# Performance work log

Hardware: AMD Instinct MI355X
Metric: run time of the kernel (lower is better)

The kernel has to match this reference:

```python
import jax, jax.numpy as jnp
from jax import lax
import numpy as np

D_MODEL = 1024
BATCH = 32
SEQ = 256
DEPTH = 4
DEC_BATCH = 8
DEC_SEQ = 2048
PAST_LEN = 256

GRID_W = 64
HEAD_DIM = 64
CONV_CH = D_MODEL // 4
CONV_K = 31
ATTN_W = (D_MODEL - CONV_CH) // 2
GQA_HEADS = ATTN_W // HEAD_DIM
GQA_KV_HEADS = GQA_HEADS // 3
GQA_GROUP = GQA_HEADS // GQA_KV_HEADS
NA_HEADS = ATTN_W // HEAD_DIM
D_FF = 4 * D_MODEL
NA_WIN_R = 8
NA_WIN_C = 16
NA_CB = 16
NA_KC = NA_CB + NA_WIN_C
Q_BLOCK = 128
ROPE_THETA = 10000.0
EPS = 1e-6
NEG_INF = -1e30


def _rms(x, g):
    xf = x.astype(jnp.float32)
    y = xf * lax.rsqrt(jnp.mean(xf * xf, axis=-1, keepdims=True) + EPS)
    return (y * g.astype(jnp.float32)).astype(x.dtype)


def _layer_norm(x, g, b):
    xf = x.astype(jnp.float32)
    mu = jnp.mean(xf, axis=-1, keepdims=True)
    var = jnp.mean(jnp.square(xf - mu), axis=-1, keepdims=True)
    y = (xf - mu) * lax.rsqrt(var + EPS)
    return (y * g.astype(jnp.float32) + b.astype(jnp.float32)).astype(x.dtype)


def _modulation(cvec, w, b):
    m = (jax.nn.silu(cvec) @ w + b)[:, None, :]
    return jnp.split(m, 6, axis=-1)


def _axial_rope(x):
    n = x.shape[1]
    t = jnp.arange(n)
    positions = ((t // GRID_W).astype(jnp.float32), (t % GRID_W).astype(jnp.float32))
    half = HEAD_DIM // 2
    quarter = half // 2
    inv = 1.0 / (ROPE_THETA ** (jnp.arange(quarter, dtype=jnp.float32) * 2.0 / half))
    xf = x.astype(jnp.float32)
    parts = []
    for axis_i, p in enumerate(positions):
        seg = xf[..., axis_i * half:(axis_i + 1) * half]
        ang = p[:, None] * inv[None, :]
        cos = jnp.cos(ang)[None, :, None, :]
        sin = jnp.sin(ang)[None, :, None, :]
        s1, s2 = seg[..., :quarter], seg[..., quarter:]
        parts.append(s1 * cos - s2 * sin)
        parts.append(s2 * cos + s1 * sin)
    return jnp.concatenate(parts, axis=-1).astype(x.dtype)


def _blocked_attention(q, k, v):
    B, Lq, Hkv, G, Dh = q.shape
    nb = Lq // Q_BLOCK
    qb = jnp.moveaxis(q.reshape(B, nb, Q_BLOCK, Hkv, G, Dh), 1, 0)
    scale = Dh ** -0.5

    def one(qblk):
        s = jnp.einsum('bqhgd,bkhd->bhgqk', qblk, k, preferred_element_type=jnp.float32) * scale
        p = jax.nn.softmax(s, axis=-1).astype(v.dtype)
        return jnp.einsum('bhgqk,bkhd->bqhgd', p, v)

    out = lax.map(one, qb)
    return jnp.moveaxis(out, 0, 1).reshape(B, Lq, Hkv * G * Dh)


def _neighborhood_attention(q, k, v, kc, vc, rpb):
    B, S, H, Dh = q.shape
    rows = S // GRID_W
    wr = min(NA_WIN_R, rows)
    ncb = GRID_W // NA_CB
    qg = q.reshape(B, rows, ncb, NA_CB, H, Dh)
    kg = k.reshape(B, rows, GRID_W, H, Dh)
    vg = v.reshape(B, rows, GRID_W, H, Dh)
    m = np.arange(ncb)
    qcols = m[:, None] * NA_CB + np.arange(NA_CB)[None, :]
    kb = np.clip(m * NA_CB - NA_WIN_C // 2, 0, GRID_W - NA_KC)
    kcols = kb[:, None] + np.arange(NA_KC)[None, :]
    cs = np.clip(qcols - NA_WIN_C // 2, 0, GRID_W - NA_WIN_C)
    col_mask = (kcols[:, None, :] >= cs[..., None]) & (kcols[:, None, :] < cs[..., None] + NA_WIN_C)
    col_off = np.clip(kcols[:, None, :] - qcols[..., None] + NA_WIN_C - 1, 0, 2 * NA_WIN_C - 2)
    col_bias = rpb.astype(jnp.float32)[:, :, col_off]
    scale = Dh ** -0.5

    def one_row(r):
        rs = jnp.clip(r - wr // 2, 0, rows - wr)
        kr = lax.dynamic_slice_in_dim(kg, rs, wr, axis=1)[:, :, kcols]
        vr = lax.dynamic_slice_in_dim(vg, rs, wr, axis=1)[:, :, kcols]
        qr = lax.dynamic_index_in_dim(qg, r, axis=1, keepdims=False)
        row_off = rs + jnp.arange(wr) - r + NA_WIN_R - 1
        bias = jnp.take(col_bias, row_off, axis=1).transpose(0, 2, 3, 1, 4)
        s_loc = jnp.einsum('bmqhd,bamkhd->bhmqak', qr, kr, preferred_element_type=jnp.float32) * scale + bias[None]
        s_loc = jnp.where(col_mask[None, None, :, :, None, :], s_loc, NEG_INF)
        s_loc = s_loc.reshape(B, H, ncb, NA_CB, wr * NA_KC)
        s_ctx = jnp.einsum('bmqhd,bkhd->bhmqk', qr, kc, preferred_element_type=jnp.float32) * scale
        p = jax.nn.softmax(jnp.concatenate([s_loc, s_ctx], axis=-1), axis=-1).astype(v.dtype)
        p_loc = p[..., :wr * NA_KC].reshape(B, H, ncb, NA_CB, wr, NA_KC)
        p_ctx = p[..., wr * NA_KC:]
        return (jnp.einsum('bhmqak,bamkhd->bmqhd', p_loc, vr)
                + jnp.einsum('bhmqk,bkhd->bmqhd', p_ctx, vc))

    out = lax.map(one_row, jnp.arange(rows))
    return jnp.moveaxis(out, 0, 1).reshape(B, S, H * Dh)


def _conv_module(u, dw_w, dw_b, ln_g, ln_b):
    a, g = jnp.split(u, 2, axis=-1)
    h = a * jax.nn.sigmoid(g)
    h = lax.conv_general_dilated(h, dw_w[:, None, :], window_strides=(1,),
                                 padding=[(CONV_K // 2, CONV_K // 2)],
                                 dimension_numbers=('NWC', 'WIO', 'NWC'),
                                 feature_group_count=CONV_CH) + dw_b
    return jax.nn.silu(_layer_norm(h, ln_g, ln_b))


def _layer(x, mod, lw, ctx):
    (n1, n2, w_in, dw_w, dw_b, ln_g, ln_b, aqg, akg, nqg, nkg, rpb, w_out, w1, w2) = lw
    sh1, sc1, g1, sh2, sc2, g2 = mod
    B, L, _ = x.shape
    h = _rms(x, n1) * (1 + sc1) + sh1
    sizes = [2 * CONV_CH, GQA_HEADS * HEAD_DIM, GQA_KV_HEADS * HEAD_DIM, GQA_KV_HEADS * HEAD_DIM,
             NA_HEADS * HEAD_DIM, NA_HEADS * HEAD_DIM, NA_HEADS * HEAD_DIM]
    idx = [int(s) for s in np.cumsum(sizes)[:-1]]
    u_conv, qa, ka, va, qn, kn, vn = jnp.split(h @ w_in, idx, axis=-1)
    a_out = _conv_module(u_conv, dw_w, dw_b, ln_g, ln_b)
    qa = _rms(qa.reshape(B, L, GQA_HEADS, HEAD_DIM), aqg)
    ka = _rms(ka.reshape(B, L, GQA_KV_HEADS, HEAD_DIM), akg)
    va = va.reshape(B, L, GQA_KV_HEADS, HEAD_DIM)
    qn = _rms(qn.reshape(B, L, NA_HEADS, HEAD_DIM), nqg)
    kn = _rms(kn.reshape(B, L, NA_HEADS, HEAD_DIM), nkg)
    vn = vn.reshape(B, L, NA_HEADS, HEAD_DIM)
    if ctx is None:
        b_out = _blocked_attention(qa.reshape(B, L, GQA_KV_HEADS, GQA_GROUP, HEAD_DIM), ka, va)
        c_out = _blocked_attention(qn[:, :, :, None, :], kn, vn)
        new_ctx = (ka, va, kn, vn)
    else:
        ck_a, cv_a, ck_n, cv_n = ctx
        qa = _axial_rope(qa)
        ka = _axial_rope(ka)
        b_out = _blocked_attention(qa.reshape(B, L, GQA_KV_HEADS, GQA_GROUP, HEAD_DIM),
                                   jnp.concatenate([ka, ck_a], axis=1),
                                   jnp.concatenate([va, cv_a], axis=1))
        c_out = _neighborhood_attention(qn, kn, vn, ck_n, cv_n, rpb)
        new_ctx = None
    x = x + g1 * (jnp.concatenate([a_out, b_out, c_out], axis=-1) @ w_out)
    h = _rms(x, n2) * (1 + sc2) + sh2
    x = x + g2 * (jnp.square(jax.nn.relu(h @ w1)) @ w2)
    return x, new_ctx


def setup_inputs(seed: int = 0) -> dict:
    key = jax.random.key(seed)
    ks = jax.random.split(key, 32)
    f32 = jnp.float32
    nrm = lambda k, shape, s: jax.random.normal(k, shape, f32) * s
    D = D_MODEL
    in_w = 2 * CONV_CH + (GQA_HEADS + 2 * GQA_KV_HEADS) * HEAD_DIM + 3 * NA_HEADS * HEAD_DIM
    return {
        'x_prompt': nrm(ks[0], (BATCH, SEQ, D), 1.0),
        'x_sample': nrm(ks[1], (DEC_BATCH, DEC_SEQ, D), 1.0),
        'cache_attn_k': nrm(ks[2], (DEC_BATCH, DEPTH, PAST_LEN, GQA_KV_HEADS, HEAD_DIM), 1.0),
        'cache_attn_v': nrm(ks[3], (DEC_BATCH, DEPTH, PAST_LEN, GQA_KV_HEADS, HEAD_DIM), 1.0),
        'cache_na_k': nrm(ks[4], (DEC_BATCH, DEPTH, PAST_LEN, NA_HEADS, HEAD_DIM), 1.0),
        'cache_na_v': nrm(ks[5], (DEC_BATCH, DEPTH, PAST_LEN, NA_HEADS, HEAD_DIM), 1.0),
        'c': nrm(ks[6], (DEC_BATCH, D), 1.0),
        'c_ctx': nrm(ks[7], (D,), 1.0),
        'ada_w': nrm(ks[8], (DEPTH, D, 6 * D), 0.5 * D ** -0.5),
        'ada_b': nrm(ks[9], (DEPTH, 6 * D), 0.02),
        'norm1_g': 1.0 + nrm(ks[10], (DEPTH, D), 0.05),
        'norm2_g': 1.0 + nrm(ks[11], (DEPTH, D), 0.05),
        'w_in': nrm(ks[12], (DEPTH, D, in_w), D ** -0.5),
        'conv_dw_w': nrm(ks[13], (DEPTH, CONV_K, CONV_CH), CONV_K ** -0.5),
        'conv_dw_b': nrm(ks[14], (DEPTH, CONV_CH), 0.02),
        'conv_ln_g': 1.0 + nrm(ks[15], (DEPTH, CONV_CH), 0.05),
        'conv_ln_b': nrm(ks[16], (DEPTH, CONV_CH), 0.02),
        'attn_q_g': 1.0 + nrm(ks[17], (DEPTH, HEAD_DIM), 0.05),
        'attn_k_g': 1.0 + nrm(ks[18], (DEPTH, HEAD_DIM), 0.05),
        'na_q_g': 1.0 + nrm(ks[19], (DEPTH, HEAD_DIM), 0.05),
        'na_k_g': 1.0 + nrm(ks[20], (DEPTH, HEAD_DIM), 0.05),
        'na_rpb': nrm(ks[21], (DEPTH, NA_HEADS, 2 * NA_WIN_R - 1, 2 * NA_WIN_C - 1), 0.5),
        'w_out': nrm(ks[22], (DEPTH, D, D), D ** -0.5),
        'mlp_w1': nrm(ks[23], (DEPTH, D, D_FF), D ** -0.5),
        'mlp_w2': nrm(ks[24], (DEPTH, D_FF, D), D_FF ** -0.5),
    }


def reference(x_prompt, x_sample, cache_attn_k, cache_attn_v, cache_na_k, cache_na_v, c, c_ctx,
              ada_w, ada_b, norm1_g, norm2_g, w_in, conv_dw_w, conv_dw_b, conv_ln_g, conv_ln_b,
              attn_q_g, attn_k_g, na_q_g, na_k_g, na_rpb, w_out, mlp_w1, mlp_w2):
    xp = x_prompt
    xs = x_sample
    ak, av, nk, nv = [], [], [], []
    for l in range(DEPTH):
        lw = (norm1_g[l], norm2_g[l], w_in[l], conv_dw_w[l], conv_dw_b[l], conv_ln_g[l], conv_ln_b[l],
              attn_q_g[l], attn_k_g[l], na_q_g[l], na_k_g[l], na_rpb[l], w_out[l], mlp_w1[l], mlp_w2[l])
        mod_ctx = _modulation(c_ctx[None, :], ada_w[l], ada_b[l])
        xp, (k_a, v_a, k_n, v_n) = _layer(xp, mod_ctx, lw, None)
        ak.append(k_a)
        av.append(v_a)
        nk.append(k_n)
        nv.append(v_n)
        mod_lat = _modulation(c, ada_w[l], ada_b[l])
        ctx = (cache_attn_k[:, l], cache_attn_v[:, l], cache_na_k[:, l], cache_na_v[:, l])
        xs, _ = _layer(xs, mod_lat, lw, ctx)
    new_attn_k = jnp.stack(ak, axis=1)
    new_attn_v = jnp.stack(av, axis=1)
    new_na_k = jnp.stack(nk, axis=1)
    new_na_v = jnp.stack(nv, axis=1)
    return (xp, xs, new_attn_k, new_attn_v, new_na_k, new_na_v)
```

## Files before the change

### kernel.hip

```cpp
#include <hip/hip_runtime.h>
#include <hip/hip_cooperative_groups.h>
#include <cstdio>
#include <cstdint>
namespace cg = cooperative_groups;
namespace pg8 {
#define PG8_LAS __attribute__((address_space(3)))
typedef unsigned short bf16_t;
typedef short bf16x8 __attribute__((ext_vector_type(8)));
typedef float f32x4 __attribute__((ext_vector_type(4)));
typedef unsigned u32x4 __attribute__((ext_vector_type(4)));
constexpr int BM = 256, BK = 64, HALF = 128, HTB = HALF * BK * 2  , STAGE_BYTES = 8 * HTB, NXCD = 8, WGM = 8;

__host__ __device__ __forceinline__ int lds_byte(int r, int c) { const int st = (r >> 4) * 2 + (c >> 5), rr = r & 15, cc = c & 31, ob = rr * 64 + cc * 2; return st * 1024 + (ob ^ (((ob >> 9) & 1) << 5)); }
__host__ __device__ __forceinline__ void stage_rc(int b, int& R, int& C) { const int st = b / 1024, sb = b % 1024, swz = sb ^ (((sb >> 9) & 1) << 5); R = (st >> 1) * 16 + swz / 64; C = (st & 1) * 32 + (swz % 64) / 2; }
__host__ __device__ __forceinline__ int perm32(int rho) { const int n = rho >> 4, i = rho & 15; return 8 * (i >> 2) + 4 * n + (i & 3); }

struct Unit { int pm, pn; };
struct Gemm { const bf16_t* A; const bf16_t* Bt; int M, N, K; };

struct StaticOrder {
    int nM, nN, nwg, G, c;
    __host__ __device__ void init(int M, int N, int G_, int c_) { nM = M / BM; nN = N / BM; nwg = nM * nN; G = G_; c = c_; }
    __host__ __device__ bool next(int i, Unit& u) const {
        const long L = (long)i * G + c; if (L >= nwg) return false;
// ... 307 lines not shown
        float hv[8];
        if (t >= 0 && t < L) {
            const bf16_t* p = RAW + (size_t)(seq0 + t) * INW + c8 * 8;
            const u32x4 wa = *(const u32x4*)p, wg = *(const u32x4*)(p + 256);
            float a[8], g[8]; unpack8(wa, a); unpack8(wg, g);
#pragma unroll
            for (int e = 0; e < 8; ++e) hv[e] = a[e] * sigmoidf_(g[e]);
        } else {
#pragma unroll
            for (int e = 0; e < 8; ++e) hv[e] = 0.f;
        }
        float* d = lds + rr * 256 + c8 * 8;
        *(f32x4*)d = (f32x4){hv[0], hv[1], hv[2], hv[3]}; *(f32x4*)(d + 4) = (f32x4){hv[4], hv[5], hv[6], hv[7]};
    }
    __syncthreads();
    const int c = tid & 255, th = tid >> 8;
    float w[31];
#pragma unroll
    for (int k = 0; k < 31; ++k) w[k] = dw_w[(size_t)(l * 31 + k) * 256 + c];
    const float bias = dw_b[l * 256 + c];
    float outv[32];
#pragma unroll
    for (int ch = 0; ch < 2; ++ch) {
        float hv[46];
#pragma unroll
        for (int i = 0; i < 46; ++i) hv[i] = lds[(th * 32 + ch * 16 + i) * 256 + c];
#pragma unroll
        for (int o = 0; o < 16; ++o) {
            float s = bias;
#pragma unroll
            for (int k = 0; k < 31; ++k) s += hv[o + k] * w[k];
            outv[ch * 16 + o] = s;
        }
    }
    __syncthreads();
#pragma unroll
    for (int o = 0; o < 32; ++o) lds[(th * 32 + o) * 256 + c] = outv[o];
    __syncthreads();
    const int wave = tid >> 6, lane = tid & 63;
    const f32x4 g4 = *(const f32x4*)(ln_g + l * 256 + 4 * lane), b4 = *(const f32x4*)(ln_b + l * 256 + 4 * lane);
#pragma unroll
    for (int i = 0; i < 8; ++i) {
        const int tk = wave * 8 + i;
        const f32x4 v = *(const f32x4*)(lds + tk * 256 + 4 * lane);
        const float mean = wave_sum((v.x + v.y) + (v.z + v.w)) * (1.f / 256.f);
        const f32x4 dv = v - mean;
        const float var = wave_sum((dv.x * dv.x + dv.y * dv.y) + (dv.z * dv.z + dv.w * dv.w)) * (1.f / 256.f);
        const float rstd = rsqrtf(var + EPS);
        f32x4 y = dv * rstd * g4 + b4;
        y.x *= sigmoidf_(y.x); y.y *= sigmoidf_(y.y); y.z *= sigmoidf_(y.z); y.w *= sigmoidf_(y.w);
        u32x2 o; o.x = pk2(y.x, y.y); o.y = pk2(y.z, y.w);
        *(u32x2*)(ATT + (size_t)(row0 + tk) * D + 4 * lane) = o;
    }
    __syncthreads();
}

struct PrepP { const bf16_t* RAW; bf16_t* Q; bf16_t* K; bf16_t* VT; float* out; const float *aqg, *akg, *nqg, *nkg; };
DI void qkv_unit(int ct, int l, const PrepP& P, bf16_t* ldsv, int tid) {
    const int row0 = ct * 64;
    const bool prompt = row0 < MP;
    int seq0, L, sb;
    if (prompt) { seq0 = row0 & ~255; L = 256; sb = row0 >> 8; } else { seq0 = MP + ((row0 - MP) & ~2047); L = 2048; sb = (row0 - MP) >> 11; }
    const int t0 = row0 - seq0;
    {
    const int lane = tid & 63, wave = __builtin_amdgcn_readfirstlane(tid >> 6), half = lane >> 5;
    for (int wi = wave; wi < 40; wi += 8) {
        const int hd = wi >> 1, tok = (wi & 1) * 32 + (lane & 31);
        const int row = row0 + tok, t = t0 + tok;
        int rcol; const float* gw; bool isq;
        if (hd < 6) { rcol = 512 + 64 * hd; gw = P.aqg; isq = true; }
        else if (hd < 8) { rcol = 896 + 64 * (hd - 6); gw = P.akg; isq = false; }
        else if (hd < 14) { rcol = 1152 + 64 * (hd - 8); gw = P.nqg; isq = true; }
        else { rcol = 1536 + 64 * (hd - 14); gw = P.nkg; isq = false; }
        float v[32];
        const bf16_t* rp = P.RAW + (size_t)row * INW + rcol + 32 * half;
#pragma unroll
        for (int c = 0; c < 4; ++c) { const u32x4 wv = *(const u32x4*)(rp + 8 * c); float tmp[8]; unpack8(wv, tmp);
#pragma unroll
            for (int e2 = 0; e2 < 8; ++e2) v[8 * c + e2] = tmp[e2]; }
        float ss = 0.f;
#pragma unroll
        for (int d = 0; d < 32; ++d) ss += v[d] * v[d];
        ss += __shfl_xor(ss, 32);
        const float rstd = rsqrtf(ss * (1.f / 64.f) + EPS);
        const float* gp = gw + l * 64 + 32 * half;
#pragma unroll
        for (int c4 = 0; c4 < 8; ++c4) { const f32x4 g4 = *(const f32x4*)(gp + 4 * c4); v[4 * c4] *= rstd * g4.x; v[4 * c4 + 1] *= rstd * g4.y; v[4 * c4 + 2] *= rstd * g4.z; v[4 * c4 + 3] *= rstd * g4.w; }
        if ((!prompt) && (hd < 8)) {
            const float pos = (float)(half ? (t & 63) : (t >> 6));
#pragma unroll
            for (int j = 0; j < 16; ++j) {
                const float inv = exp2f(-(float)j * 0.8304820237218406f);
                float sn, cs; __sincosf(pos * inv, &sn, &cs);
                const float a = v[j], b = v[16 + j];
                v[j] = a * cs - b * sn; v[16 + j] = b * cs + a * sn;
            }
        }
        if (isq) {
            const int qh = (hd < 6) ? hd : 6 + (hd - 8);
            bf16_t* qp = P.Q + (prompt ? ((size_t)(sb * 12 + qh) * 8 + (t >> 5)) * 2048 : (size_t)MP * 768 + ((size_t)(sb * 12 + qh) * 64 + (t >> 5)) * 2048) + (t & 31) * 8 + half * 1024;
#pragma unroll
            for (int c = 0; c < 4; ++c) {
                u32x4 o; o.x = pk2(v[8 * c] * QSCALE, v[8 * c + 1] * QSCALE); o.y = pk2(v[8 * c + 2] * QSCALE, v[8 * c + 3] * QSCALE);
                o.z = pk2(v[8 * c + 4] * QSCALE, v[8 * c + 5] * QSCALE); o.w = pk2(v[8 * c + 6] * QSCALE, v[8 * c + 7] * QSCALE);
                *(u32x4*)(qp + c * 256) = o;
            }
        } else {
            const int kh = (hd < 8) ? (hd - 6) : 2 + (hd - 14);
            bf16_t* kp = P.K + (prompt ? ((size_t)(sb * 8 + kh) * 8 + (t >> 5)) * 2048 : (size_t)MP * 512 + ((size_t)(sb * 8 + kh) * 64 + (t >> 5)) * 2048) + (t & 31) * 8 + half * 1024;
#pragma unroll
            for (int c = 0; c < 4; ++c) {
                u32x4 o; o.x = pk2(v[8 * c], v[8 * c + 1]); o.y = pk2(v[8 * c + 2], v[8 * c + 3]); o.z = pk2(v[8 * c + 4], v[8 * c + 5]); o.w = pk2(v[8 * c + 6], v[8 * c + 7]);
                *(u32x4*)(kp + c * 256) = o;
            }
            if (prompt) {
                float* op;
                if (hd < 8) op = P.out + OFF_AK + ((((size_t)sb * 4 + l) * 256 + t) * 2 + (hd - 6)) * 64 + 32 * half;
                else        op = P.out + OFF_NK + ((((size_t)sb * 4 + l) * 256 + t) * 6 + (hd - 14)) * 64 + 32 * half;
#pragma unroll
                for (int c4 = 0; c4 < 8; ++c4) *(f32x4*)(op + 4 * c4) = (f32x4){v[4 * c4], v[4 * c4 + 1], v[4 * c4 + 2], v[4 * c4 + 3]};
            }
        }
    }
    }
    for (int it = tid; it < 64 * 64; it += 512) {
        const int tok = it >> 6, ch = it & 63;
        const int cc = ch * 8, rcol = (cc < 128) ? 1024 + cc : 1920 + (cc - 128);
        const u32x4 wv = *(const u32x4*)(P.RAW + (size_t)(row0 + tok) * INW + rcol);
        *(u32x4*)(ldsv + tok * 512 + cc) = wv;
        if (prompt) {
            float v[8]; unpack8(wv, v);
            const int t = t0 + tok; float* op;
            if (cc < 128) op = P.out + OFF_AV + (((size_t)sb * 4 + l) * 256 + t) * 128 + cc;
            else          op = P.out + OFF_NV + (((size_t)sb * 4 + l) * 256 + t) * 384 + (cc - 128);
            *(f32x4*)op = (f32x4){v[0], v[1], v[2], v[3]}; *(f32x4*)(op + 4) = (f32x4){v[4], v[5], v[6], v[7]};
        }
    }
    __syncthreads();
    for (int it = tid; it < 512 * 8; it += 512) {
        const int hd_d = it & 511, g = it >> 9;
        unsigned short e[8];
#pragma unroll
        for (int jj = 0; jj < 8; ++jj) { const int p = 8 * g + jj; const int key = (p & ~31) + permkey(p & 31); e[jj] = ldsv[key * 512 + hd_d]; }
        u32x4 o; o.x = e[0] | ((unsigned)e[1] << 16); o.y = e[2] | ((unsigned)e[3] << 16); o.z = e[4] | ((unsigned)e[5] << 16); o.w = e[6] | ((unsigned)e[7] << 16);
        const int vh = hd_d >> 6, dd = hd_d & 63, tile = (t0 >> 5) + (g >> 2);
        const size_t base = prompt ? ((size_t)(sb * 8 + vh) * 8 + tile) * 2048 : (size_t)MP * 512 + ((size_t)(sb * 8 + vh) * 64 + tile) * 2048;
        *(u32x4*)(P.VT + base + ((((dd >> 5) * 2 + ((g >> 1) & 1)) * 2 + (g & 1)) * 32 + (dd & 31)) * 8) = o;
    }
    __syncthreads();
}

struct Seg { const bf16_t* k; const bf16_t* v; int nt; };
#define MFMA32(a, b, c) __builtin_amdgcn_mfma_f32_32x32x16_bf16((a), (b), (c), 0, 0, 0)
DI void ld_k(const Seg& A, const Seg& B, int t, int lane, bf16x8 (&kf)[4]) {
    const bf16_t* kp = (t < A.nt) ? A.k + (size_t)t * 2048 : B.k + (size_t)(t - A.nt) * 2048;
#pragma unroll
    for (int kk = 0; kk < 4; ++kk) kf[kk] = *(const bf16x8*)(kp + kk * 512 + lane * 8);
}
DI void ld_v(const Seg& A, const Seg& B, int t, int lane, bf16x8 (&vf)[2][2]) {
    const bf16_t* vp = (t < A.nt) ? A.v + (size_t)t * 2048 : B.v + (size_t)(t - A.nt) * 2048;
#pragma unroll
    for (int db = 0; db < 2; ++db)
#pragma unroll
        for (int s = 0; s < 2; ++s) vf[db][s] = *(const bf16x8*)(vp + (db * 2 + s) * 512 + lane * 8);
}
template <bool NA> DI void attn_wave(const bf16_t* Qp, const Seg A, const Seg B, bf16_t* Op, const float* rpbh, int r, int rs, int lane_) {
    int lane = lane_; asm volatile("" : "+v"(lane));
    const int r32 = lane & 31, hi = lane >> 5;
    bf16x8 qf[2][4];
#pragma unroll
    for (int qb = 0; qb < 2; ++qb)
#pragma unroll
        for (int kk = 0; kk < 4; ++kk) qf[qb][kk] = *(const bf16x8*)(Qp + qb * 2048 + kk * 512 + lane * 8);
    f32x16 o[2][2];
#pragma unroll
    for (int a = 0; a < 2; ++a)
#pragma unroll
        for (int b = 0; b < 2; ++b)
#pragma unroll
            for (int i = 0; i < 16; ++i) o[a][b][i] = 0.f;
    float mrun[2] = {-1e30f, -1e30f}, lrun[2] = {0.f, 0.f};
    const int nt = A.nt + B.nt;
    bf16x8 kf[4], vf[2][2], kn[4];
    ld_k(A, B, 0, lane, kf);
    for (int t = 0; t < nt; ++t) {
        const int tn = (t + 1 < nt) ? t + 1 : t;
        ld_v(A, B, t, lane, vf);
        ld_k(A, B, tn, lane, kn);
#pragma unroll
        for (int qb = 0; qb < 2; ++qb) {
            f32x16 s;
#pragma unroll
            for (int i = 0; i < 16; ++i) s[i] = 0.f;
#pragma unroll
            for (int kk = 0; kk < 4; ++kk) s = MFMA32(kf[kk], qf[qb][kk], s);
            if (NA) {
                if (t < A.nt) {
                    const int a = t >> 1, half = t & 1;
                    const float* bp = rpbh + (rs + a - r + 7) * 31;
                    const int qc = 32 * qb + r32; const int cs = min(max(qc - 8, 0), 48);
#pragma unroll
                    for (int i = 0; i < 16; ++i) {
                        const int kc = 32 * half + crow(i, hi);
                        const bool valid = (kc >= cs) && (kc < cs + 16);
                        const int co = min(max(kc - qc + 15, 0), 30);
                        const float bia = bp[co] * LOG2E;
                        s[i] = valid ? s[i] + bia : -1e30f;
                    }
                }
            }
            float mx = s[0];
#pragma unroll
            for (int i = 1; i < 16; ++i) mx = fmaxf(mx, s[i]);
            mx = fmaxf(mx, __shfl_xor(mx, 32));
            const float mn = fmaxf(mrun[qb], mx);
            const float alpha = __builtin_amdgcn_exp2f(mrun[qb] - mn);
            mrun[qb] = mn;
            float ps = 0.f;
#pragma unroll
            for (int i = 0; i < 16; ++i) { const float p = __builtin_amdgcn_exp2f(s[i] - mn); s[i] = p; ps += p; }
            lrun[qb] = lrun[qb] * alpha + ps;
#pragma unroll
            for (int i = 0; i < 16; ++i) { o[qb][0][i] *= alpha; o[qb][1][i] *= alpha; }
            u32x4 p0, p1;
            p0.x = pk2(s[0], s[1]); p0.y = pk2(s[2], s[3]); p0.z = pk2(s[4], s[5]); p0.w = pk2(s[6], s[7]);
            p1.x = pk2(s[8], s[9]); p1.y = pk2(s[10], s[11]); p1.z = pk2(s[12], s[13]); p1.w = pk2(s[14], s[15]);
            const bf16x8 P0 = __builtin_bit_cast(bf16x8, p0), P1 = __builtin_bit_cast(bf16x8, p1);
#pragma unroll
            for (int db = 0; db < 2; ++db) { o[qb][db] = MFMA32(vf[db][0], P0, o[qb][db]); o[qb][db] = MFMA32(vf[db][1], P1, o[qb][db]); }
        }
#pragma unroll
        for (int kk = 0; kk < 4; ++kk) kf[kk] = kn[kk];
    }
#pragma unroll
    for (int qb = 0; qb < 2; ++qb) {
        const float lt = lrun[qb] + __shfl_xor(lrun[qb], 32);
        const float inv = 1.f / lt;
        bf16_t* orow = Op + (size_t)(32 * qb + r32) * D;
#pragma unroll
        for (int db = 0; db < 2; ++db)
#pragma unroll
            for (int g = 0; g < 4; ++g) {
                u32x2 w; w.x = pk2(o[qb][db][4 * g] * inv, o[qb][db][4 * g + 1] * inv); w.y = pk2(o[qb][db][4 * g + 2] * inv, o[qb][db][4 * g + 3] * inv);
                *(u32x2*)(orow + 32 * db + 8 * g + 4 * hi) = w;
            }
    }
}

struct AttnP { const bf16_t *Q, *K, *VT, *KCA, *VCA, *KCN, *VCN; bf16_t* ATT; const float* rpb; };
DI void attn_run_unit(int uid, int l, const AttnP& P, int lane) {
    const Seg none{nullptr, nullptr, 0};
    const size_t QS = (size_t)MP * 768, KS = (size_t)MP * 512;
    if (uid < 1536) {
        const int qc = uid & 31, bh = uid >> 5, b = bh / 6, h = bh - 6 * b, kvh = h / 3;
        const int row0 = MP + b * 2048;
        Seg A{P.K + KS + (size_t)(b * 8 + kvh) * 64 * 2048, P.VT + KS + (size_t)(b * 8 + kvh) * 64 * 2048, 64};
        Seg B{P.KCA + (size_t)((b * 4 + l) * 2 + kvh) * 16384, P.VCA + (size_t)((b * 4 + l) * 2 + kvh) * 16384, 8};
        attn_wave<false>(P.Q + QS + ((size_t)(b * 12 + h) * 64 + 2 * qc) * 2048, A, B, P.ATT + (size_t)(row0 + qc * 64) * D + 256 + h * 64, nullptr, 0, 0, lane);
    } else if (uid < 3072) {
        const int u = uid - 1536, r = u & 31, bh = u >> 5, b = bh / 6, h = bh - 6 * b;
        const int row0 = MP + b * 2048, rs = min(max(r - 4, 0), 24);
        Seg A{P.K + KS + ((size_t)(b * 8 + 2 + h) * 64 + 2 * rs) * 2048, P.VT + KS + ((size_t)(b * 8 + 2 + h) * 64 + 2 * rs) * 2048, 16};
        Seg B{P.KCN + (size_t)((b * 4 + l) * 6 + h) * 16384, P.VCN + (size_t)((b * 4 + l) * 6 + h) * 16384, 8};
        attn_wave<true>(P.Q + QS + ((size_t)(b * 12 + 6 + h) * 64 + 2 * r) * 2048, A, B, P.ATT + (size_t)(row0 + r * 64) * D + 640 + h * 64, P.rpb + (size_t)(l * 6 + h) * 15 * 31, r, rs, lane);
    } else if (uid < 3840) {
        const int u = uid - 3072, qc = u & 3, bh = u >> 2, b = bh / 6, h = bh - 6 * b, kvh = h / 3;
        const int row0 = b * 256;
        Seg A{P.K + (size_t)(b * 8 + kvh) * 8 * 2048, P.VT + (size_t)(b * 8 + kvh) * 8 * 2048, 8};
        attn_wave<false>(P.Q + ((size_t)(b * 12 + h) * 8 + 2 * qc) * 2048, A, none, P.ATT + (size_t)(row0 + qc * 64) * D + 256 + h * 64, nullptr, 0, 0, lane);
    } else {
        const int u = uid - 3840, qc = u & 3, bh = u >> 2, b = bh / 6, h = bh - 6 * b;
        const int row0 = b * 256;
        Seg A{P.K + (size_t)(b * 8 + 2 + h) * 8 * 2048, P.VT + (size_t)(b * 8 + 2 + h) * 8 * 2048, 8};
        attn_wave<false>(P.Q + ((size_t)(b * 12 + 6 + h) * 8 + 2 * qc) * 2048, A, none, P.ATT + (size_t)(row0 + qc * 64) * D + 640 + h * 64, nullptr, 0, 0, lane);
    }
}

struct Args {
    const float* in[25]; float* out; unsigned char* ws; int ph_lo, ph_hi;
};
#define XB_TMO      128
#define XB_XCNT(j)  (256  + 64 * (j))
#define XB_XSUB(j)  (1280 + 64 * (j))
#define XB_XGEN(j)  (2304 + 64 * (j))
#define XB_TOP      3328
#define XB_TOPGEN   3392
#define XCD_BAR_WORDS 3456
#define XB_SPIN_CAP (1u << 18)

__device__ __forceinline__ unsigned xb_ld(unsigned* p)              { return __hip_atomic_load(p, __ATOMIC_RELAXED, __HIP_MEMORY_SCOPE_AGENT); }
__device__ __forceinline__ unsigned xb_add(unsigned* p, unsigned v) { return __hip_atomic_fetch_add(p, v, __ATOMIC_RELAXED, __HIP_MEMORY_SCOPE_AGENT); }
__device__ __forceinline__ unsigned xb_xcc_id() { return (unsigned)__builtin_amdgcn_s_getreg((3 << 11) | 20) & 0xFu; }
#define XB_SPIN(cond, bar) do { unsigned _sp = 0; while (cond) { __builtin_amdgcn_s_sleep(1); \
    if ((++_sp & 255u) == 0u) { if (xb_ld(&(bar)[XB_TMO])) break; if (_sp > XB_SPIN_CAP) { atomicAdd(&(bar)[XB_TMO], 1u); break; } } } } while (0)

struct XcdBarrier {
    unsigned* bar; unsigned x;
    volatile LAS unsigned* st;
};

__device__ __forceinline__ XcdBarrier xcd_barrier_post(unsigned* bar, volatile LAS unsigned* st) {
    XcdBarrier b; b.bar = bar; b.x = xb_xcc_id(); b.st = st;
    if (threadIdx.x == 0) (void)xb_add(&bar[XB_XCNT(b.x)], 1u);
    return b;
}
__device__ __forceinline__ void xcd_barrier_complete(unsigned* bar, unsigned x, unsigned& nloc, unsigned& nx) {
    const unsigned G = gridDim.x * gridDim.y * gridDim.z;
    unsigned sum, cnt, mine, sp = 0u;
    for (;;) {
        sum = 0u; cnt = 0u; mine = 0u;
#pragma unroll
        for (unsigned j = 0; j < 16; ++j) { const unsigned c = xb_ld(&bar[XB_XCNT(j)]); sum += c; cnt += (c > 0u) ? 1u : 0u; mine = (j == x) ? c : mine; }
        if (sum == G) break;
        __builtin_amdgcn_s_sleep(1);
        if ((++sp & 255u) == 0u) { if (xb_ld(&bar[XB_TMO])) break; if (sp > XB_SPIN_CAP) { atomicAdd(&bar[XB_TMO], 1u); break; } }
    }
    nloc = mine > 0u ? mine : 1u; nx = cnt > 0u ? cnt : 1u;
}

__device__ __forceinline__ void xcd_barrier(const XcdBarrier& b) {
    asm volatile("s_waitcnt vmcnt(0)" ::: "memory");
    __syncthreads();
    if (threadIdx.x == 0) {
        unsigned* bar = b.bar;
        __builtin_amdgcn_s_waitcnt(0);
        unsigned nloc = b.st[0], nx = b.st[1];
        if (nloc == 0u) { xcd_barrier_complete(bar, b.x, nloc, nx); b.st[0] = nloc; b.st[1] = nx; }
        const unsigned old = xb_add(&bar[XB_XSUB(b.x)], 1u);
        const unsigned gen = old / nloc;
        if (old + 1u == (gen + 1u) * nloc) {
            __builtin_amdgcn_fence(__ATOMIC_RELEASE, "agent");
            asm volatile("s_waitcnt vmcnt(0)" ::: "memory");
            const unsigned og = xb_add(&bar[XB_TOP], 1u);
            const unsigned tg = og / nx;
            if (og + 1u == (tg + 1u) * nx) xb_add(&bar[XB_TOPGEN], 1u);
            else XB_SPIN(xb_ld(&bar[XB_TOPGEN]) == tg, bar);
            __builtin_amdgcn_fence(__ATOMIC_ACQUIRE, "agent");
            xb_add(&bar[XB_XGEN(b.x)], 1u);
            asm volatile("s_waitcnt vmcnt(0)" ::: "memory");
        } else {
            XB_SPIN(xb_ld(&bar[XB_XGEN(b.x)]) == gen, bar);
            __builtin_amdgcn_fence(__ATOMIC_ACQUIRE, "agent");
            asm volatile("s_waitcnt vmcnt(0)" ::: "memory");
        }
    }
    __syncthreads();
}

typedef const __attribute__((address_space(4))) char* kargp_t;
DI const float* ldin(int i) { kargp_t kp = (kargp_t)__builtin_amdgcn_kernarg_segment_ptr(); asm volatile("" : "+s"(kp)); return (const float*)(*(const __attribute__((address_space(4))) unsigned long long*)(kp + 8 * i)); }
DI float* ldout() { return (float*)ldin(25); }
DI unsigned char* ldws() { return (unsigned char*)ldin(26); }
DI int opq_tid() { int t = threadIdx.x; asm volatile("" : "+v"(t)); return t; }

__global__ void __launch_bounds__(512, 2) fwd_kernel(Args a) {
    extern __shared__ __attribute__((aligned(16))) unsigned char lds[];
    cg::grid_group grid = cg::this_grid();
    const int G = gridDim.x, bx = blockIdx.x, NGW = G * 8;
    const int lo = a.ph_lo, hi = a.ph_hi;
#define IN(k) (lo <= (k) && (k) < hi)
    volatile LAS unsigned* MISC = (volatile LAS unsigned*)((LAS unsigned char*)lds + 131072);
    if (threadIdx.x < 16) MISC[threadIdx.x] = 0u;
    __syncthreads();
    XcdBarrier xbar; xbar.bar = (unsigned*)ldws(); xbar.x = 0; xbar.st = nullptr;
    if (hi - lo > 1) xbar = xcd_barrier_post((unsigned*)ldws(), MISC + 8);
    if (hi < 0) grid.sync();
#define SEAM(k) do { if (IN(k) && (k) + 1 < hi) xcd_barrier(xbar); } while (0)
#define WSP(T, off) ((T*)(ws + (off)))

    for (int sx_ = 0; sx_ < SYNCX; ++sx_) xcd_barrier(xbar);
    if (IN(0)) for (int rep_ = 0; rep_ < REP_P; ++rep_) {
        if (rep_) xcd_barrier(xbar);
        const int tid = opq_tid(), lane = tid & 63, wave = __builtin_amdgcn_readfirstlane(tid >> 6), gw = bx * 8 + wave;
        unsigned char* ws = ldws();
        {
            const float *cvec = ldin(6), *c_ctx = ldin(7), *ada_w = ldin(8), *ada_b = ldin(9);
            float* mod = WSP(float, WS_MOD);
            for (int u = bx; u < DEPTH * 96; u += G) {
                const int l = u / 96, nb = u - l * 96;
                gemv9_unit(ada_w + (size_t)l * D * 6144, 6144, nb * 64, c_ctx, cvec, D, true, ada_b + l * 6144, mod + (size_t)l * NMOD * 6144, 6144, (float*)lds, tid);
            }
        }
        {
            const float *w_in = ldin(12), *w_out = ldin(22), *w1 = ldin(23), *w2 = ldin(24);
            bf16_t *WIN = WSP(bf16_t, WS_WIN), *WOUT = WSP(bf16_t, WS_WOUT), *W1T = WSP(bf16_t, WS_W1), *W2T = WSP(bf16_t, WS_W2);
            LAS float* scr = (LAS float*)((LAS unsigned char*)lds + wave * 16384);
            constexpr int I_IN = 16 * 72, I_OUT = 16 * 32, I_1 = 16 * 128, I_2 = 64 * 32, I_L = I_IN + I_OUT + I_1 + I_2;
            for (int it = gw; it < DEPTH * I_L; it += NGW) {
                const int l = it / I_L; int r = it - l * I_L;
                if (r < I_IN) { transpose_item(w_in + (size_t)l * D * INW, D, INW, WIN + (size_t)l * INW * D, scr, r, lane); continue; } r -= I_IN;
                if (r < I_OUT) { transpose_item(w_out + (size_t)l * D * D, D, D, WOUT + (size_t)l * D * D, scr, r, lane); continue; } r -= I_OUT;
                if (r < I_1) { transpose_item(w1 + (size_t)l * D * FF, D, FF, W1T + (size_t)l * FF * D, scr, r, lane); continue; } r -= I_1;
                transpose_item(w2 + (size_t)l * FF * D, FF, D, W2T + (size_t)l * D * FF, scr, r, lane);
            }
        }
        {
            const float *cache_ak = ldin(2), *cache_av = ldin(3), *cache_nk = ldin(4), *cache_nv = ldin(5);
            bf16_t *KCA = WSP(bf16_t, WS_KCA), *VCA = WSP(bf16_t, WS_VCA), *KCN = WSP(bf16_t, WS_KCN), *VCN = WSP(bf16_t, WS_VCN);
            const int gt = bx * 512 + tid, NGT = G * 512;
            for (int e = gt; e < 8 * 4 * 256 * 8 * 8; e += NGT) {
                const int c8 = e & 7, hh = (e >> 3) & 7, key = (e >> 6) & 255, bl = e >> 14;
                const float* src; bf16_t* dst;
                if (hh < 2) { src = cache_ak + (((size_t)bl * 256 + key) * 2 + hh) * 64 + 8 * c8; dst = KCA + (((size_t)bl * 2 + hh) * 8 + (key >> 5)) * 2048 + (c8 * 32 + (key & 31)) * 8; }
                else { src = cache_nk + (((size_t)bl * 256 + key) * 6 + (hh - 2)) * 64 + 8 * c8; dst = KCN + (((size_t)bl * 6 + (hh - 2)) * 8 + (key >> 5)) * 2048 + (c8 * 32 + (key & 31)) * 8; }
                const f32x4 v0 = *(const f32x4*)src, v1 = *(const f32x4*)(src + 4);
                u32x4 o; o.x = pk2(v0.x, v0.y); o.y = pk2(v0.z, v0.w); o.z = pk2(v1.x, v1.y); o.w = pk2(v1.z, v1.w);
                *(u32x4*)dst = o;
            }
            for (int e = gt; e < 8 * 4 * 8 * 32 * 64; e += NGT) {
                const int d = e & 63, g = (e >> 6) & 31, hh = (e >> 11) & 7, bl = e >> 14;
                unsigned short q[8];
#pragma unroll
                for (int jj = 0; jj < 8; ++jj) {
                    const int p = 8 * g + jj, key = (p & ~31) + permkey(p & 31);
                    const float v = (hh < 2) ? cache_av[(((size_t)bl * 256 + key) * 2 + hh) * 64 + d] : cache_nv[(((size_t)bl * 256 + key) * 6 + (hh - 2)) * 64 + d];
                    q[jj] = (unsigned short)(pk2(v, 0.f) & 0xffffu);
                }
                u32x4 o; o.x = q[0] | ((unsigned)q[1] << 16); o.y = q[2] | ((unsigned)q[3] << 16); o.z = q[4] | ((unsigned)q[5] << 16); o.w = q[6] | ((unsigned)q[7] << 16);
                const int voff = (g >> 2) * 2048 + ((((d >> 5) * 2 + ((g >> 1) & 1)) * 2 + (g & 1)) * 32 + (d & 31)) * 8;
                bf16_t* dst = (hh < 2) ? VCA + ((size_t)bl * 2 + hh) * 16384 + voff : VCN + ((size_t)bl * 6 + (hh - 2)) * 16384 + voff;
                *(u32x4*)dst = o;
            }
        }
    }
    SEAM(0);
    if (IN(1)) for (int rep_ = 0; rep_ < REP_P; ++rep_) {
        if (rep_) xcd_barrier(xbar);
        const int tid = opq_tid(), lane = tid & 63, wave = __builtin_amdgcn_readfirstlane(tid >> 6), gw = bx * 8 + wave;
        unsigned char* ws = ldws();
        float* mod = WSP(float, WS_MOD);
        {
            const float *w_in = ldin(12), *w1 = ldin(23);
            float *bias1 = WSP(float, WS_BIAS1), *bias2 = WSP(float, WS_BIAS2);
            for (int u = bx; u < DEPTH * 100; u += G) {
                const int l = u / 100; int r = u - l * 100;
                const float* ml = mod + (size_t)l * NMOD * 6144;
                if (r < 36) gemv9_unit(w_in + (size_t)l * D * INW, INW, r * 64, ml, ml + 6144, 6144, false, nullptr, bias1 + (size_t)l * NMOD * INW, INW, (float*)lds, tid);
                else { r -= 36; gemv9_unit(w1 + (size_t)l * D * FF, FF, r * 64, ml + 3072, ml + 6144 + 3072, 6144, false, nullptr, bias2 + (size_t)l * NMOD * FF, FF, (float*)lds, tid); }
            }
        }
        {
            const float *x_prompt = ldin(0), *x_sample = ldin(1), *norm1_g = ldin(10);
            bf16_t* XG = WSP(bf16_t, WS_XG); float* ssq = WSP(float, WS_SSQ);
            for (int row = gw; row < M; row += NGW) {
                const float* xr = (row < MP) ? x_prompt + (size_t)row * D : x_sample + (size_t)(row - MP) * D;
                const float* scp = mod + (size_t)modidx(row) * 6144 + 1024;
                float s = 0.f;
#pragma unroll
                for (int j = 0; j < 4; ++j) {
                    const int c = 256 * j + 4 * lane;
                    const f32x4 v = *(const f32x4*)(xr + c);
                    s += (v.x * v.x + v.y * v.y) + (v.z * v.z + v.w * v.w);
                    const f32x4 y = v * (*(const f32x4*)(norm1_g + c)) * (*(const f32x4*)(scp + c) + 1.0f);
                    u32x2 w; w.x = pk2(y.x, y.y); w.y = pk2(y.z, y.w);
                    *(u32x2*)(XG + (size_t)row * D + c) = w;
                }
                s = wave_sum(s);
                if (lane < 16) ssq[(size_t)row * 16 + lane] = (lane == 0) ? s : 0.f;
            }
        }
    }
    SEAM(1);
#pragma nounroll
    for (int l_ = 0; l_ < DEPTH; ++l_) {
        int l = l_; asm volatile("" : "+s"(l));
        const int p0 = 2 + 6 * l;
        if (IN(p0)) for (int rep_ = 0; rep_ < REP_G1; ++rep_) {
            unsigned char* ws = ldws();
            pg8::Gemm g{WSP(bf16_t, WS_XG), WSP(bf16_t, WS_WIN) + (size_t)l * INW * D, M, INW, D}; pg8::StaticOrder S; S.init(M, INW, G, bx);
            EpiLin<0> E{WSP(bf16_t, WS_RAW), INW, WSP(float, WS_BIAS1) + (size_t)l * NMOD * INW, INW, WSP(float, WS_SSQ)};
            pg8::gemm_phase<EpiLin<0>, pg8::StaticOrder, true, true>((LAS unsigned char*)lds, g, S, E);
        }
        SEAM(p0);
        if (IN(p0 + 1)) for (int rep_ = 0; rep_ < REP_PREP; ++rep_) {
            const int tid = opq_tid();
            unsigned char* ws = ldws();
            for (int u = bx; u < 768; u += G) {
                if (u < 384) conv_unit(u, l, WSP(bf16_t, WS_RAW), WSP(bf16_t, WS_ATT), ldin(13), ldin(14), ldin(15), ldin(16), (float*)lds, tid);
                else { PrepP P{WSP(bf16_t, WS_RAW), WSP(bf16_t, WS_Q), WSP(bf16_t, WS_K), WSP(bf16_t, WS_VT), ldout(), ldin(17), ldin(18), ldin(19), ldin(20)}; qkv_unit(u - 384, l, P, (bf16_t*)lds, tid); }
            }
        }
        SEAM(p0 + 1);
        if (IN(p0 + 2)) for (int rep_ = 0; rep_ < REP_ATTN; ++rep_) {
            const int tid = opq_tid(), lane = tid & 63, wave = __builtin_amdgcn_readfirstlane(tid >> 6), gw = bx * 8 + wave;
            unsigned char* ws = ldws();
            AttnP P{WSP(bf16_t, WS_Q), WSP(bf16_t, WS_K), WSP(bf16_t, WS_VT), WSP(bf16_t, WS_KCA), WSP(bf16_t, WS_VCA), WSP(bf16_t, WS_KCN), WSP(bf16_t, WS_VCN), WSP(bf16_t, WS_ATT), ldin(21)};
            const bool bal = (NGW == 2048);
            const int nu = bal ? (gw < 1536 ? 2 : 3) : (4608 - gw + NGW - 1) / NGW;
            for (int k = 0; k < nu; ++k) {
                const int uid = bal ? (gw < 1536 ? (k == 0 ? gw : 3072 + gw) : 1536 + 3 * (gw - 1536) + k) : gw + k * NGW;
                attn_run_unit(uid, l, P, lane);
            }
        }
        SEAM(p0 + 2);
        if (IN(p0 + 3)) {
            unsigned char* ws = ldws(); float* X = ldout();
            const float* ml = WSP(float, WS_MOD) + (size_t)l * NMOD * 6144;
            pg8::Gemm g{WSP(bf16_t, WS_ATT), WSP(bf16_t, WS_WOUT) + (size_t)l * D * D, M, D, D}; pg8::StaticOrder S; S.init(M, D, G, bx);
            EpiRes E{l == 0 ? ldin(0) : X, l == 0 ? ldin(1) : X + (size_t)MP * D, X, ml + 2048, ldin(11) + l * D, ml + 4096, WSP(bf16_t, WS_XG), WSP(float, WS_SSQ), 1};
            pg8::gemm_phase<EpiRes, pg8::StaticOrder, true, true>((LAS unsigned char*)lds, g, S, E);
            SEAM(p0 + 3);
        }
        if (IN(p0 + 4)) for (int rep_ = 0; rep_ < REP_G3; ++rep_) {
            unsigned char* ws = ldws();
            pg8::Gemm g{WSP(bf16_t, WS_XG), WSP(bf16_t, WS_W1) + (size_t)l * FF * D, M, FF, D}; pg8::StaticOrder S; S.init(M, FF, G, bx);
            EpiLin<1> E{WSP(bf16_t, WS_H1), FF, WSP(float, WS_BIAS2) + (size_t)l * NMOD * FF, FF, WSP(float, WS_SSQ)};
            pg8::gemm_phase<EpiLin<1>, pg8::StaticOrder, true, true>((LAS unsigned char*)lds, g, S, E);
        }
        SEAM(p0 + 4);
        if (IN(p0 + 5)) {
            unsigned char* ws = ldws(); float* X = ldout();
            const float* ml = WSP(float, WS_MOD) + (size_t)l * NMOD * 6144;
            pg8::Gemm g{WSP(bf16_t, WS_H1), WSP(bf16_t, WS_W2) + (size_t)l * D * FF, M, D, FF}; pg8::StaticOrder S; S.init(M, D, G, bx);
            const int nx = (l + 1 < DEPTH) ? 1 : 0; const int ln = nx ? l + 1 : l;
            EpiRes E{X, X + (size_t)MP * D, X, ml + 5120, ldin(10) + ln * D, WSP(float, WS_MOD) + (size_t)ln * NMOD * 6144 + 1024, WSP(bf16_t, WS_XG), WSP(float, WS_SSQ), nx};
            pg8::gemm_phase<EpiRes, pg8::StaticOrder, true, true>((LAS unsigned char*)lds, g, S, E);
            SEAM(p0 + 5);
        }
    }
#undef IN
#undef SEAM
#undef WSP
}

extern "C" void kernel_launch(void* const* d_in, const int* in_sizes, int n_in, void* d_out, int out_size, void* d_ws, size_t ws_size, hipStream_t stream) {
    static int grid = 0;
    if (grid == 0) {
        if (n_in != 25 || ws_size < WS_END) { fprintf(stderr, "kernel_launch: need 25 inputs and >= %zu bytes of workspace; got %d, %zu\n", (size_t)WS_END, n_in, ws_size); grid = -1; return; }
        int dev = 0, cus = 0, per_cu = 0;
        hipGetDevice(&dev);
        hipDeviceGetAttribute(&cus, hipDeviceAttributeMultiprocessorCount, dev);
        if (hipFuncSetAttribute((const void*)fwd_kernel, hipFuncAttributeMaxDynamicSharedMemorySize, LDS_BYTES) != hipSuccess) { fprintf(stderr, "kernel_launch: hipFuncSetAttribute failed\n"); grid = -1; return; }
        if (hipOccupancyMaxActiveBlocksPerMultiprocessor(&per_cu, (const void*)fwd_kernel, 512, LDS_BYTES) != hipSuccess || per_cu < 1) { fprintf(stderr, "kernel_launch: occupancy query says %d\n", per_cu); per_cu = 1; }
        (void)hipGetLastError();
        grid = cus * per_cu;
    }
    if (grid < 0) return;
    if (hipMemsetAsync(d_ws, 0, 16384, stream) != hipSuccess) { fprintf(stderr, "kernel_launch: memset failed\n"); return; }
    Args a{};
    for (int i = 0; i < 25; ++i) a.in[i] = (const float*)d_in[i];
    a.out = (float*)d_out; a.ws = (unsigned char*)d_ws;
#if MK_SINGLE
    a.ph_lo = 0; a.ph_hi = NPH;
    void* args[] = {&a};
    hipError_t e = hipLaunchCooperativeKernel((const void*)fwd_kernel, dim3(grid), dim3(512), args, LDS_BYTES, stream);
    if (e != hipSuccess) fprintf(stderr, "cooperative launch failed: %s (grid %d)\n", hipGetErrorString(e), grid);
#else
    for (int ph = 0; ph < NPH; ++ph) {
        a.ph_lo = ph; a.ph_hi = ph + 1;
        hipLaunchKernelGGL(fwd_kernel, dim3(grid), dim3(512), LDS_BYTES, stream, a);
    }
#endif
}
```

Baseline: 4.624 ms.

## Stage attention K/V tiles through LDS ring and remap units by XCD

```diff
diff --git a/kernel.hip b/kernel.hip
--- a/kernel.hip
+++ b/kernel.hip
@@ -483,21 +483,21 @@
 
 struct Seg { const bf16_t* k; const bf16_t* v; int nt; };
 #define MFMA32(a, b, c) __builtin_amdgcn_mfma_f32_32x32x16_bf16((a), (b), (c), 0, 0, 0)
-DI void ld_k(const Seg& A, const Seg& B, int t, int lane, bf16x8 (&kf)[4]) {
+DI void issue_tile(const Seg& A, const Seg& B, int t, int lane, LAS unsigned char* slot) {
     const bf16_t* kp = (t < A.nt) ? A.k + (size_t)t * 2048 : B.k + (size_t)(t - A.nt) * 2048;
-#pragma unroll
-    for (int kk = 0; kk < 4; ++kk) kf[kk] = *(const bf16x8*)(kp + kk * 512 + lane * 8);
-}
-DI void ld_v(const Seg& A, const Seg& B, int t, int lane, bf16x8 (&vf)[2][2]) {
     const bf16_t* vp = (t < A.nt) ? A.v + (size_t)t * 2048 : B.v + (size_t)(t - A.nt) * 2048;
 #pragma unroll
-    for (int db = 0; db < 2; ++db)
-#pragma unroll
-        for (int s = 0; s < 2; ++s) vf[db][s] = *(const bf16x8*)(vp + (db * 2 + s) * 512 + lane * 8);
-}
-template <bool NA> DI void attn_wave(const bf16_t* Qp, const Seg A, const Seg B, bf16_t* Op, const float* rpbh, int r, int rs, int lane_) {
+    for (int i = 0; i < 4; ++i) __builtin_amdgcn_global_load_lds((const unsigned*)(kp + i * 512 + lane * 8), (LAS unsigned*)(slot + i * 1024), 16, 0, 0);
+#pragma unroll
+    for (int i = 0; i < 4; ++i) __builtin_amdgcn_global_load_lds((const unsigned*)(vp + i * 512 + lane * 8), (LAS unsigned*)(slot + 4096 + i * 1024), 16, 0, 0);
+}
+template <bool NA> DI void attn_wave(const bf16_t* Qp, const Seg A, const Seg B, bf16_t* Op, const float* rpbh, int r, int rs, int lane_, LAS unsigned char* ring, LAS float* biasl) {
     int lane = lane_; asm volatile("" : "+v"(lane));
     const int r32 = lane & 31, hi = lane >> 5;
+    const int nt = A.nt + B.nt;
+    issue_tile(A, B, 0, lane, ring);
+    issue_tile(A, B, 1, lane, ring + 8192);
+    if (NA) { for (int i = lane; i < 15 * 31; i += 64) biasl[i] = rpbh[i] * LOG2E; }
     bf16x8 qf[2][4];
 #pragma unroll
     for (int qb = 0; qb < 2; ++qb)
@@ -511,13 +511,20 @@
 #pragma unroll
             for (int i = 0; i < 16; ++i) o[a][b][i] = 0.f;
     float mrun[2] = {-1e30f, -1e30f}, lrun[2] = {0.f, 0.f};
-    const int nt = A.nt + B.nt;
-    bf16x8 kf[4], vf[2][2], kn[4];
-    ld_k(A, B, 0, lane, kf);
+    asm volatile("s_waitcnt vmcnt(0)" ::: "memory");
+#pragma nounroll
     for (int t = 0; t < nt; ++t) {
-        const int tn = (t + 1 < nt) ? t + 1 : t;
-        ld_v(A, B, t, lane, vf);
-        ld_k(A, B, tn, lane, kn);
+        LAS unsigned char* slot = ring + (t & 1) * 8192;
+        if (t + 1 < nt) asm volatile("s_waitcnt vmcnt(8)" ::: "memory"); else asm volatile("s_waitcnt vmcnt(0)" ::: "memory");
+        bf16x8 kf[4], vf[2][2];
+#pragma unroll
+        for (int kk = 0; kk < 4; ++kk) kf[kk] = *(const LAS bf16x8*)(slot + kk * 1024 + lane * 16);
+#pragma unroll
+        for (int db = 0; db < 2; ++db)
+#pragma unroll
+            for (int s2 = 0; s2 < 2; ++s2) vf[db][s2] = *(const LAS bf16x8*)(slot + 4096 + (db * 2 + s2) * 1024 + lane * 16);
+        asm volatile("s_waitcnt lgkmcnt(0)" ::: "memory");
+        if (t + 2 < nt) issue_tile(A, B, t + 2, lane, slot);
 #pragma unroll
         for (int qb = 0; qb < 2; ++qb) {
             f32x16 s;
@@ -528,15 +535,23 @@
             if (NA) {
                 if (t < A.nt) {
                     const int a = t >> 1, half = t & 1;
-                    const float* bp = rpbh + (rs + a - r + 7) * 31;
-                    const int qc = 32 * qb + r32; const int cs = min(max(qc - 8, 0), 48);
+                    const int qc = 32 * qb + r32, cs = min(max(qc - 8, 0), 48);
+                    const int kc0 = 32 * half + 4 * hi;
+                    const LAS float* bp = biasl + (rs + a - r + 7) * 31 + (kc0 - qc + 15);
+                    float bia[16];
 #pragma unroll
                     for (int i = 0; i < 16; ++i) {
-                        const int kc = 32 * half + crow(i, hi);
+                        const int dk = (i & 3) + 8 * (i >> 2);
+                        const int co = min(max(kc0 - qc + 15 + dk, 0), 30) - (kc0 - qc + 15);
+                        bia[i] = bp[co];
+                    }
+                    asm volatile("" : "+v"(bia[0]), "+v"(bia[1]), "+v"(bia[2]), "+v"(bia[3]), "+v"(bia[4]), "+v"(bia[5]), "+v"(bia[6]), "+v"(bia[7]),
+                                      "+v"(bia[8]), "+v"(bia[9]), "+v"(bia[10]), "+v"(bia[11]), "+v"(bia[12]), "+v"(bia[13]), "+v"(bia[14]), "+v"(bia[15]));
+#pragma unroll
+                    for (int i = 0; i < 16; ++i) {
+                        const int kc = kc0 + (i & 3) + 8 * (i >> 2);
                         const bool valid = (kc >= cs) && (kc < cs + 16);
-                        const int co = min(max(kc - qc + 15, 0), 30);
-                        const float bia = bp[co] * LOG2E;
-                        s[i] = valid ? s[i] + bia : -1e30f;
+                        s[i] = valid ? s[i] + bia[i] : -1e30f;
                     }
                 }
             }
@@ -560,8 +575,6 @@
 #pragma unroll
             for (int db = 0; db < 2; ++db) { o[qb][db] = MFMA32(vf[db][0], P0, o[qb][db]); o[qb][db] = MFMA32(vf[db][1], P1, o[qb][db]); }
         }
-#pragma unroll
-        for (int kk = 0; kk < 4; ++kk) kf[kk] = kn[kk];
     }
 #pragma unroll
     for (int qb = 0; qb < 2; ++qb) {
@@ -579,32 +592,32 @@
 }
 
 struct AttnP { const bf16_t *Q, *K, *VT, *KCA, *VCA, *KCN, *VCN; bf16_t* ATT; const float* rpb; };
-DI void attn_run_unit(int uid, int l, const AttnP& P, int lane) {
-    const Seg none{nullptr, nullptr, 0};
+DI void attn_run_unit(int uid, int l, const AttnP& P, int lane, LAS unsigned char* ring, LAS float* biasl) {
     const size_t QS = (size_t)MP * 768, KS = (size_t)MP * 512;
+    Seg A, B{nullptr, nullptr, 0}; const bf16_t* Qp; bf16_t* Op; const float* rp = nullptr; int r = 0, rs = 0; bool na = false;
     if (uid < 1536) {
         const int qc = uid & 31, bh = uid >> 5, b = bh / 6, h = bh - 6 * b, kvh = h / 3;
         const int row0 = MP + b * 2048;
-        Seg A{P.K + KS + (size_t)(b * 8 + kvh) * 64 * 2048, P.VT + KS + (size_t)(b * 8 + kvh) * 64 * 2048, 64};
-        Seg B{P.KCA + (size_t)((b * 4 + l) * 2 + kvh) * 16384, P.VCA + (size_t)((b * 4 + l) * 2 + kvh) * 16384, 8};
-        attn_wave<false>(P.Q + QS + ((size_t)(b * 12 + h) * 64 + 2 * qc) * 2048, A, B, P.ATT + (size_t)(row0 + qc * 64) * D + 256 + h * 64, nullptr, 0, 0, lane);
+        A = Seg{P.K + KS + (size_t)(b * 8 + kvh) * 64 * 2048, P.VT + KS + (size_t)(b * 8 + kvh) * 64 * 2048, 64};
+        B = Seg{P.KCA + (size_t)((b * 4 + l) * 2 + kvh) * 16384, P.VCA + (size_t)((b * 4 + l) * 2 + kvh) * 16384, 8};
+        Qp = P.Q + QS + ((size_t)(b * 12 + h) * 64 + 2 * qc) * 2048; Op = P.ATT + (size_t)(row0 + qc * 64) * D + 256 + h * 64;
     } else if (uid < 3072) {
-        const int u = uid - 1536, r = u & 31, bh = u >> 5, b = bh / 6, h = bh - 6 * b;
-        const int row0 = MP + b * 2048, rs = min(max(r - 4, 0), 24);
-        Seg A{P.K + KS + ((size_t)(b * 8 + 2 + h) * 64 + 2 * rs) * 2048, P.VT + KS + ((size_t)(b * 8 + 2 + h) * 64 + 2 * rs) * 2048, 16};
-        Seg B{P.KCN + (size_t)((b * 4 + l) * 6 + h) * 16384, P.VCN + (size_t)((b * 4 + l) * 6 + h) * 16384, 8};
-        attn_wave<true>(P.Q + QS + ((size_t)(b * 12 + 6 + h) * 64 + 2 * r) * 2048, A, B, P.ATT + (size_t)(row0 + r * 64) * D + 640 + h * 64, P.rpb + (size_t)(l * 6 + h) * 15 * 31, r, rs, lane);
-    } else if (uid < 3840) {
-        const int u = uid - 3072, qc = u & 3, bh = u >> 2, b = bh / 6, h = bh - 6 * b, kvh = h / 3;
+        const int u = uid - 1536, bh = u >> 5, b = bh / 6, h = bh - 6 * b;
+        r = u & 31; rs = min(max(r - 4, 0), 24); na = true;
+        const int row0 = MP + b * 2048;
+        A = Seg{P.K + KS + ((size_t)(b * 8 + 2 + h) * 64 + 2 * rs) * 2048, P.VT + KS + ((size_t)(b * 8 + 2 + h) * 64 + 2 * rs) * 2048, 16};
+        B = Seg{P.KCN + (size_t)((b * 4 + l) * 6 + h) * 16384, P.VCN + (size_t)((b * 4 + l) * 6 + h) * 16384, 8};
+        Qp = P.Q + QS + ((size_t)(b * 12 + 6 + h) * 64 + 2 * r) * 2048; Op = P.ATT + (size_t)(row0 + r * 64) * D + 640 + h * 64;
+        rp = P.rpb + (size_t)(l * 6 + h) * 15 * 31;
+    } else {
+        const int nah = uid >= 3840;
+        const int u = uid - (nah ? 3840 : 3072), qc = u & 3, bh = u >> 2, b = bh / 6, h = bh - 6 * b, kh = nah ? 2 + h : h / 3;
         const int row0 = b * 256;
-        Seg A{P.K + (size_t)(b * 8 + kvh) * 8 * 2048, P.VT + (size_t)(b * 8 + kvh) * 8 * 2048, 8};
-        attn_wave<false>(P.Q + ((size_t)(b * 12 + h) * 8 + 2 * qc) * 2048, A, none, P.ATT + (size_t)(row0 + qc * 64) * D + 256 + h * 64, nullptr, 0, 0, lane);
-    } else {
-        const int u = uid - 3840, qc = u & 3, bh = u >> 2, b = bh / 6, h = bh - 6 * b;
-        const int row0 = b * 256;
-        Seg A{P.K + (size_t)(b * 8 + 2 + h) * 8 * 2048, P.VT + (size_t)(b * 8 + 2 + h) * 8 * 2048, 8};
-        attn_wave<false>(P.Q + ((size_t)(b * 12 + 6 + h) * 8 + 2 * qc) * 2048, A, none, P.ATT + (size_t)(row0 + qc * 64) * D + 640 + h * 64, nullptr, 0, 0, lane);
-    }
+        A = Seg{P.K + (size_t)(b * 8 + kh) * 8 * 2048, P.VT + (size_t)(b * 8 + kh) * 8 * 2048, 8};
+        Qp = P.Q + ((size_t)(b * 12 + (nah ? 6 : 0) + h) * 8 + 2 * qc) * 2048; Op = P.ATT + (size_t)(row0 + qc * 64) * D + (nah ? 640 : 256) + h * 64;
+    }
+    if (na) attn_wave<true>(Qp, A, B, Op, rp, r, rs, lane, ring, biasl);
+    else attn_wave<false>(Qp, A, B, Op, rp, r, rs, lane, ring, biasl);
 }
 
 struct Args {
@@ -632,7 +645,7 @@
 
 __device__ __forceinline__ XcdBarrier xcd_barrier_post(unsigned* bar, volatile LAS unsigned* st) {
     XcdBarrier b; b.bar = bar; b.x = xb_xcc_id(); b.st = st;
-    if (threadIdx.x == 0) (void)xb_add(&bar[XB_XCNT(b.x)], 1u);
+    if (threadIdx.x == 0) { const unsigned old_ = xb_add(&bar[XB_XCNT(b.x)], 1u); st[2] = old_; st[3] = b.x; }
     return b;
 }
 __device__ __forceinline__ void xcd_barrier_complete(unsigned* bar, unsigned x, unsigned& nloc, unsigned& nx) {
@@ -653,7 +666,7 @@
     asm volatile("s_waitcnt vmcnt(0)" ::: "memory");
     __syncthreads();
     if (threadIdx.x == 0) {
-        unsigned* bar = b.bar;
+        unsigned* bar = b.bar; asm volatile("" : "+v"(bar));
         __builtin_amdgcn_s_waitcnt(0);
         unsigned nloc = b.st[0], nx = b.st[1];
         if (nloc == 0u) { xcd_barrier_complete(bar, b.x, nloc, nx); b.st[0] = nloc; b.st[1] = nx; }
@@ -690,7 +703,7 @@
     const int G = gridDim.x, bx = blockIdx.x, NGW = G * 8;
     const int lo = a.ph_lo, hi = a.ph_hi;
 #define IN(k) (lo <= (k) && (k) < hi)
-    volatile LAS unsigned* MISC = (volatile LAS unsigned*)((LAS unsigned char*)lds + 131072);
+    volatile LAS unsigned* MISC = (volatile LAS unsigned*)((LAS unsigned char*)lds + 146432);
     if (threadIdx.x < 16) MISC[threadIdx.x] = 0u;
     __syncthreads();
     XcdBarrier xbar; xbar.bar = (unsigned*)ldws(); xbar.x = 0; xbar.st = nullptr;
@@ -816,11 +829,29 @@
             const int tid = opq_tid(), lane = tid & 63, wave = __builtin_amdgcn_readfirstlane(tid >> 6), gw = bx * 8 + wave;
             unsigned char* ws = ldws();
             AttnP P{WSP(bf16_t, WS_Q), WSP(bf16_t, WS_K), WSP(bf16_t, WS_VT), WSP(bf16_t, WS_KCA), WSP(bf16_t, WS_VCA), WSP(bf16_t, WS_KCN), WSP(bf16_t, WS_VCN), WSP(bf16_t, WS_ATT), ldin(21)};
-            const bool bal = (NGW == 2048);
-            const int nu = bal ? (gw < 1536 ? 2 : 3) : (4608 - gw + NGW - 1) / NGW;
+            bool bal = (NGW == 2048) && (hi - lo > 1);
+            int xcd = bx & 7, slot = bx >> 3;
+            if (bal) {
+                for (unsigned j = 0; j < 16; ++j) bal = bal && (xb_ld(&xbar.bar[XB_XCNT(j)]) == (j < 8 ? 32u : 0u));
+                xcd = (int)MISC[11]; slot = (int)MISC[10];
+                bal = bal && xcd < 8 && slot < 32;
+            }
+            const int nu = bal ? (slot < 24 ? 2 : 3) : (4608 - gw + NGW - 1) / NGW;
             for (int k = 0; k < nu; ++k) {
-                const int uid = bal ? (gw < 1536 ? (k == 0 ? gw : 3072 + gw) : 1536 + 3 * (gw - 1536) + k) : gw + k * NGW;
-                attn_run_unit(uid, l, P, lane);
+#ifdef ATTN_PROBE
+                if (rep_ == 1 && ((ATTN_PROBE == 1) ? (slot >= 24) : (slot < 24))) break;
+#endif
+                int uid;
+                if (!bal) uid = gw + k * NGW;
+                else if (slot < 24) {
+                    const int idx = slot * 8 + wave;
+                    if (k == 0) uid = (xcd * 6 + (idx >> 5)) * 32 + (idx & 31);
+                    else { const int pb = 4 * xcd + idx / 48, r = idx % 48, kind = r / 24, rr = r % 24; uid = (kind ? 3840 : 3072) + (pb * 6 + (rr >> 2)) * 4 + (rr & 3); }
+                } else {
+                    const int idx = k * 64 + (slot - 24) * 8 + wave;
+                    uid = 1536 + (xcd * 6 + (idx >> 5)) * 32 + (idx & 31);
+                }
+                attn_run_unit(uid, l, P, lane, (LAS unsigned char*)lds + wave * 16384, (LAS float*)((LAS unsigned char*)lds + 131072 + wave * 1920));
             }
         }
         SEAM(p0 + 2);
```

New measurement: 4.342 ms. -6.1%, faster.
